# Kernel optimization log

Hardware: AMD Instinct MI355X
Metric: run time of the kernel (lower is better)

## Reference

```python
import math
import jax
import jax.numpy as jnp
from jax import lax

D_MODEL = 2048
BATCH = 2
SEQ = 4096
DEPTH = 4
DEC_BATCH = 32
DEC_SEQ = 8
PAST_LEN = 16384

N_MIXERS = 3
N_A = (DEPTH + 2) // 3
N_B = (DEPTH + 1) // 3
N_C = DEPTH // 3
RMS_EPS = 1e-6
D_FF = 5632
POOL_WINDOWS = (2, 4, 8, 16)
POOL_GROUPS = 4
POOL_GROUP_DIM = D_MODEL // POOL_GROUPS
POOL_BUF = max(POOL_WINDOWS) - 1
HEAD_DIM = 64
N_HEADS = D_MODEL // HEAD_DIM
N_KV_HEADS = 4
GQA_GROUP = N_HEADS // N_KV_HEADS
ATT_DIM = N_HEADS * HEAD_DIM
KV_DIM = N_KV_HEADS * HEAD_DIM
QKV_DIM = ATT_DIM + 2 * KV_DIM
WINDOW = 128
ATT_SCALE = HEAD_DIM ** -0.5
T5_BUCKETS = 32
T5_MAX_DISTANCE = 128
NEG_INF = -1e30
RWKV_N = 64
RWKV_HEADS = D_MODEL // RWKV_N
DECAY_LORA = 96
AAA_LORA = 96
GATE_LORA = 256
GN_EPS = 64e-5


def rms_norm(x, g):
    xf = x.astype(jnp.float32)
    y = xf * lax.rsqrt(jnp.mean(xf * xf, axis=-1, keepdims=True) + RMS_EPS)
    return (y * g).astype(x.dtype)


def swiglu(x, w_gate, w_up, w_down):
    return (jax.nn.silu(x @ w_gate) * (x @ w_up)) @ w_down


def pool_mix(u, prefix, pos0, w_pool, scale):
    B, T, D = u.shape
    xe = u if prefix is None else jnp.concatenate([prefix.astype(u.dtype), u], axis=1)
    P = xe.shape[1] - T
    cs = jnp.cumsum(xe.astype(jnp.float32), axis=1)
    cs = jnp.concatenate([jnp.zeros((B, 1, D), jnp.float32), cs], axis=1)
    hi = P + 1 + jnp.arange(T)
    pos = pos0 + jnp.arange(T)
    means = []
    for gi, w in enumerate(POOL_WINDOWS):
        cs_g = cs[..., gi * POOL_GROUP_DIM:(gi + 1) * POOL_GROUP_DIM]
        lo = jnp.maximum(hi - w, 0)
        cnt = jnp.minimum(w, pos + 1).astype(jnp.float32)
        means.append((cs_g[:, hi] - cs_g[:, lo]) / cnt[None, :, None])
    mean = jnp.stack(means, axis=2)
    diff = mean - u.reshape(B, T, POOL_GROUPS, POOL_GROUP_DIM).astype(jnp.float32)
    out = jnp.einsum('btgc,gcd->btgd', diff.astype(u.dtype), w_pool).reshape(B, T, D)
    return out * scale, xe[:, -POOL_BUF:]


def t5_bucket(dist):
    dist = jnp.maximum(dist, 0)
    exact = T5_BUCKETS // 2
    ratio = jnp.log(jnp.maximum(dist, 1).astype(jnp.float32) / exact) / math.log(T5_MAX_DISTANCE / exact)
    large = jnp.minimum(exact + (ratio * (T5_BUCKETS - exact)).astype(jnp.int32), T5_BUCKETS - 1)
    return jnp.where(dist < exact, dist, large)


def rel_bias_for(dist, rel_bias):
    b = rel_bias.astype(jnp.float32)[t5_bucket(dist)]
    return jnp.transpose(b, (2, 0, 1)).reshape(N_KV_HEADS, GQA_GROUP, *dist.shape)


def swa_qkv(u, w_qkv, b_qkv):
    B, T, _ = u.shape
    qkv = u @ w_qkv + b_qkv
    q = qkv[..., :ATT_DIM].reshape(B, T, N_KV_HEADS, GQA_GROUP, HEAD_DIM)
    k = qkv[..., ATT_DIM:ATT_DIM + KV_DIM].reshape(B, T, N_KV_HEADS, HEAD_DIM)
    v = qkv[..., ATT_DIM + KV_DIM:].reshape(B, T, N_KV_HEADS, HEAD_DIM)
    return q, k, v


def sink_attend(q, k, v, bias, valid, sinks):
    s = jnp.einsum('...qhgd,...khd->...hgqk', q, k).astype(jnp.float32) * ATT_SCALE + bias
    s = jnp.where(valid, s, NEG_INF)
    sink = sinks.astype(jnp.float32).reshape(N_KV_HEADS, GQA_GROUP, 1, 1)
    m = jnp.maximum(jnp.max(s, axis=-1, keepdims=True), sink)
    p = jnp.exp(s - m)
    p = p / (jnp.sum(p, axis=-1, keepdims=True) + jnp.exp(sink - m))
    return jnp.einsum('...hgqk,...khd->...qhgd', p.astype(v.dtype), v)


def swa_prompt(u, w_qkv, b_qkv, w_o, b_o, sinks, rel_bias):
    B, T, _ = u.shape
    q, k, v = swa_qkv(u, w_qkv, b_qkv)
    nb = T // WINDOW
    qb = q.reshape(B, nb, WINDOW, N_KV_HEADS, GQA_GROUP, HEAD_DIM)

    def band(t):
        tb = t.reshape(B, nb, WINDOW, N_KV_HEADS, HEAD_DIM)
        prev = jnp.concatenate([jnp.zeros_like(tb[:, :1]), tb[:, :-1]], axis=1)
        return jnp.concatenate([prev, tb], axis=2)

    qi = jnp.arange(WINDOW)[:, None]
    kj = jnp.arange(2 * WINDOW)[None, :]
    dist = qi + WINDOW - kj
    blk = jnp.arange(nb)[:, None, None]
    valid = (dist >= 0) & (dist < WINDOW) & ((blk > 0) | (kj >= WINDOW))
    o = sink_attend(qb, band(k), band(v), rel_bias_for(dist, rel_bias), valid[:, None, None], sinks)
    o = o.reshape(B, T, ATT_DIM) @ w_o + b_o
    return o, k[:, -WINDOW:], v[:, -WINDOW:]


def swa_sample(u, k_buf, v_buf, w_qkv, b_qkv, w_o, b_o, sinks, rel_bias):
    B, T, _ = u.shape
    q, k, v = swa_qkv(u, w_qkv, b_qkv)
    kf = jnp.concatenate([k_buf.astype(k.dtype), k], axis=1)
    vf = jnp.concatenate([v_buf.astype(v.dtype), v], axis=1)
    nbuf = k_buf.shape[1]
    qi = jnp.arange(T)[:, None]
    kj = jnp.arange(nbuf + T)[None, :]
    dist = qi + nbuf - kj
    key_pos = PAST_LEN - nbuf + kj
    valid = (dist >= 0) & (dist < WINDOW) & (key_pos >= 0)
    o = sink_attend(q, kf, vf, rel_bias_for(dist, rel_bias), valid, sinks)
    o = o.reshape(B, T, ATT_DIM) @ w_o + b_o
    return o, kf[:, -WINDOW:], vf[:, -WINDOW:]


def rwkv7_mix(u, shift_prev, wkv0, mu, w_r, w_k, w_v, w_o, w0, w1, w2, a0, a1, a2, g1, g2,
              k_k, k_a, r_k, ln_w, ln_b):
    B, T, D = u.shape
    u_prev = jnp.concatenate([shift_prev[:, None].astype(u.dtype), u[:, :-1]], axis=1)
    dx = u_prev - u
    xr, xw, xk, xv, xa, xg = (u + dx * mu[i] for i in range(6))
    r = xr @ w_r
    k = xk @ w_k
    v = xv @ w_v
    logw = -jax.nn.softplus(-(w0 + jnp.tanh(xw @ w1) @ w2).astype(jnp.float32)) - 0.5
    decay = jnp.exp(-jnp.exp(logw))
    a = jax.nn.sigmoid((a0 + (xa @ a1) @ a2).astype(jnp.float32))
    g = jax.nn.sigmoid(xg @ g1) @ g2

    def heads(t):
        return t.astype(jnp.float32).reshape(*t.shape[:-1], RWKV_HEADS, RWKV_N)

    r, k, v, decay, a = heads(r), heads(k), heads(v), heads(decay), heads(a)
    kk = k * heads(k_k)
    kk = kk / jnp.maximum(jnp.sqrt(jnp.sum(kk * kk, axis=-1, keepdims=True)), 1e-12)
    kmod = k * (1.0 + (a - 1.0) * heads(k_a))

    def step(S, inp):
        r_t, w_t, k_t, v_t, kk_t, b_t = inp
        sa = jnp.einsum('bhvk,bhk->bhv', S, -kk_t)
        S = S * w_t[:, :, None, :] + sa[..., None] * b_t[:, :, None, :] + v_t[..., None] * k_t[:, :, None, :]
        return S, jnp.einsum('bhvk,bhk->bhv', S, r_t)

    tm = lambda t: jnp.swapaxes(t, 0, 1)
    S_final, y = lax.scan(step, wkv0.astype(jnp.float32),
                          (tm(r), tm(decay), tm(kmod), tm(v), tm(kk), tm(kk * a)))
    y = tm(y)
    mean = jnp.mean(y, axis=-1, keepdims=True)
    var = jnp.mean(jnp.square(y - mean), axis=-1, keepdims=True)
    y = ((y - mean) * lax.rsqrt(var + GN_EPS)).reshape(B, T, D) * ln_w + ln_b
    y = y + (jnp.sum(r * kmod * r_k, axis=-1, keepdims=True) * v).reshape(B, T, D)
    out = (y.astype(u.dtype) * g) @ w_o
    return out, u[:, -1], S_final


def setup_inputs(seed: int = 0) -> dict:
    keys = iter(jax.random.split(jax.random.key(seed), 48))

    def nrm(shape, scale):
        return jax.random.normal(next(keys), shape, jnp.float32) * scale

    def gain(shape):
        return 1.0 + nrm(shape, 0.05)

    D = D_MODEL
    return {
        "x_prompt": nrm((BATCH, SEQ, D), 1.0),
        "x_sample": nrm((DEC_BATCH, DEC_SEQ, D), 1.0),
        "state_pool": nrm((N_A, DEC_BATCH, POOL_BUF, D), 1.0),
        "cache_win_k": nrm((N_B, DEC_BATCH, WINDOW, N_KV_HEADS, HEAD_DIM), 1.0),
        "cache_win_v": nrm((N_B, DEC_BATCH, WINDOW, N_KV_HEADS, HEAD_DIM), 1.0),
        "state_shift": nrm((N_C, DEC_BATCH, D), 1.0),
        "state_wkv": nrm((N_C, DEC_BATCH, RWKV_HEADS, RWKV_N, RWKV_N), 0.3),
        "norm_ffn1": gain((DEPTH, D)),
        "norm_mix": gain((DEPTH, D)),
        "norm_ffn2": gain((DEPTH, D)),
        "norm_final": gain((D,)),
        "ffn_w_gate": nrm((DEPTH, 2, D, D_FF), D ** -0.5),
        "ffn_w_up": nrm((DEPTH, 2, D, D_FF), D ** -0.5),
        "ffn_w_down": nrm((DEPTH, 2, D_FF, D), D_FF ** -0.5),
        "pool_w": nrm((N_A, POOL_GROUPS, POOL_GROUP_DIM, POOL_GROUP_DIM), POOL_GROUP_DIM ** -0.5),
        "pool_scale": 0.5 + nrm((N_A, D), 0.05),
        "att_w_qkv": nrm((N_B, D, QKV_DIM), D ** -0.5),
        "att_b_qkv": nrm((N_B, QKV_DIM), 0.02),
        "att_w_o": nrm((N_B, ATT_DIM, D), ATT_DIM ** -0.5),
        "att_b_o": nrm((N_B, D), 0.02),
        "att_sinks": nrm((N_B, N_HEADS), 1.0),
        "rel_bias": nrm((T5_BUCKETS, N_HEADS), 0.5),
        "rwkv_mu": jax.random.uniform(next(keys), (N_C, 6, D), jnp.float32),
        "rwkv_w_r": nrm((N_C, D, D), D ** -0.5),
        "rwkv_w_k": nrm((N_C, D, D), D ** -0.5),
        "rwkv_w_v": nrm((N_C, D, D), D ** -0.5),
        "rwkv_w_o": nrm((N_C, D, D), D ** -0.5),
        "rwkv_w0": nrm((N_C, D), 0.5),
        "rwkv_w1": nrm((N_C, D, DECAY_LORA), D ** -0.5),
        "rwkv_w2": nrm((N_C, DECAY_LORA, D), 0.5 * DECAY_LORA ** -0.5),
        "rwkv_a0": nrm((N_C, D), 0.3),
        "rwkv_a1": nrm((N_C, D, AAA_LORA), D ** -0.5),
        "rwkv_a2": nrm((N_C, AAA_LORA, D), 0.5 * AAA_LORA ** -0.5),
        "rwkv_g1": nrm((N_C, D, GATE_LORA), D ** -0.5),
        "rwkv_g2": nrm((N_C, GATE_LORA, D), GATE_LORA ** -0.5),
        "rwkv_k_k": 0.85 + nrm((N_C, D), 0.05),
        "rwkv_k_a": 1.0 + nrm((N_C, D), 0.05),
        "rwkv_r_k": nrm((N_C, RWKV_HEADS, RWKV_N), 0.1),
        "rwkv_ln_w": gain((N_C, D)),
        "rwkv_ln_b": nrm((N_C, D), 0.02),
    }


def reference(x_prompt, x_sample, state_pool, cache_win_k, cache_win_v, state_shift, state_wkv,
              norm_ffn1, norm_mix, norm_ffn2, norm_final, ffn_w_gate, ffn_w_up, ffn_w_down,
              pool_w, pool_scale, att_w_qkv, att_b_qkv, att_w_o, att_b_o, att_sinks, rel_bias,
              rwkv_mu, rwkv_w_r, rwkv_w_k, rwkv_w_v, rwkv_w_o, rwkv_w0, rwkv_w1, rwkv_w2,
              rwkv_a0, rwkv_a1, rwkv_a2, rwkv_g1, rwkv_g2, rwkv_k_k, rwkv_k_a, rwkv_r_k,
              rwkv_ln_w, rwkv_ln_b):
    xp, xs = x_prompt, x_sample
    pool_p, pool_s, wk_p, wv_p, wk_s, wv_s, sh_p, sh_s, wkv_p, wkv_s = ([] for _ in range(10))
    for l in range(DEPTH):
        j = l // N_MIXERS
        kind = l % N_MIXERS
        xp = xp + 0.5 * swiglu(rms_norm(xp, norm_ffn1[l]), ffn_w_gate[l, 0], ffn_w_up[l, 0], ffn_w_down[l, 0])
        xs = xs + 0.5 * swiglu(rms_norm(xs, norm_ffn1[l]), ffn_w_gate[l, 0], ffn_w_up[l, 0], ffn_w_down[l, 0])
        up = rms_norm(xp, norm_mix[l])
        us = rms_norm(xs, norm_mix[l])
# ... rest of the reference not shown
```

## Files before the change

kernel.hip:

```cpp
#include <hip/hip_runtime.h>
#include <cstdio>
#include <cstdint>

#ifndef N_LAUNCH_MODE
#define N_LAUNCH_MODE 0
#endif

#ifndef REP_CONV
#define REP_CONV 1
#endif
#ifndef REP_GU
#define REP_GU 1
#endif
#ifndef REP_DN
#define REP_DN 1
#endif
#ifndef REP_SCAN
#define REP_SCAN 1
#endif
#ifndef REP_CK1
#define REP_CK1 1
#endif
#ifndef REP_OTHER
#define REP_OTHER 1
// ... 7 lines not shown
typedef unsigned u32x2 __attribute__((ext_vector_type(2)));
typedef unsigned long long u64;
constexpr int KS_DN = 11, KSUB_DN = 512, KS_WO = 4, KSUB_WO = 512, KS_POOL = 2, KSUB_POOL = 256;
#ifndef XR_DN
#define XR_DN 0
#endif
#ifndef XR_WO
#define XR_WO 1
#endif
#ifndef XR_POOL
#define XR_POOL 1
#endif
#ifndef XR_LORA
#define XR_LORA 1
#endif
static_assert(XR_DN == 0, "the extra-row epilogue updates x in place (no partial slab): the down projection keeps its split-K sample sub-units, whose idle workgroups convert weights");
constexpr int KSE_DN = XR_DN ? 0 : KS_DN, KSE_WO = XR_WO ? 0 : KS_WO, KSE_POOL = XR_POOL ? 0 : KS_POOL, NP_DN = XR_DN ? 1 : KS_DN, NP_WO = XR_WO ? 1 : KS_WO, NP_POOL = XR_POOL ? 1 : KS_POOL;
constexpr float SS_SCALE = 1048576.0f, SS_INV = 1.0f / 1048576.0f;
__device__ __forceinline__ float ss_rstd(u64 v) { return 1.0f / sqrtf((float)v * (SS_INV / 2048.0f) + 1e-6f); }

constexpr int D = 2048, FF = 5632, MP = 8192, MS = 256, M = MP + MS, SEQ = 4096, NWAVES = 8, NTHREADS = 512, GRID = 256;
constexpr int NHEAD = 32, HD = 64, QKVD = 2560, DEPTH = 4;
constexpr float RMS_EPS = 1e-6f, GN_EPS = 64e-5f;
constexpr size_t O_YP = 0, O_YS = O_YP + (size_t)MP * D, O_POOLP = O_YS + (size_t)MS * D, O_POOLS = O_POOLP + 2 * 2 * 15 * D, O_WKP = O_POOLS + (size_t)2 * 32 * 15 * D,
                 O_WVP = O_WKP + 2 * 128 * 256, O_WKS = O_WVP + 2 * 128 * 256, O_WVS = O_WKS + 32 * 128 * 256, O_SHP = O_WVS + 32 * 128 * 256, O_SHS = O_SHP + 2 * D,
                 O_WKVP = O_SHS + 32 * D, O_WKVS = O_WKVP + (size_t)2 * 32 * 4096, O_END = O_WKVS + (size_t)32 * 32 * 4096;
constexpr size_t MiB = 1u << 20;
constexpr size_t WS_CTL = 0, CTL_ZERO_BYTES = 1 * MiB;
constexpr size_t WS_WGU = 2 * MiB, WGU_BYTES = (size_t)2 * FF * D * 2;
constexpr size_t WS_WD = WS_WGU + 4 * WGU_BYTES, WD_BYTES = (size_t)D * FF * 2;
constexpr size_t WS_WMIX = WS_WD + 4 * WD_BYTES;
constexpr size_t WS_X = WS_WMIX + 40 * MiB, ROWF_BYTES = (size_t)M * D * 4;
constexpr size_t WS_WMIX2 = WS_X;
static_assert(ROWF_BYTES >= 40 * MiB, "second mixer-weight region");
constexpr size_t WS_U = WS_X + ROWF_BYTES;
constexpr size_t WS_XB = WS_U + ROWF_BYTES, ROWB_BYTES = (size_t)M * D * 2;
constexpr size_t WS_BIG = WS_XB + ROWB_BYTES;
constexpr size_t WS_ACT = WS_BIG, WS_QKV = WS_BIG, WS_MIX6 = WS_BIG;
constexpr size_t WS_RKV = WS_MIX6 + 6 * ROWB_BYTES, WS_LUP = WS_RKV + 3 * ROWF_BYTES, WS_Y = WS_LUP + 3 * ROWF_BYTES, WS_HL = WS_Y + ROWF_BYTES,
                 WS_BONUS = WS_HL + (size_t)M * 768 * 2, WS_PART = WS_BONUS + 2 * MiB, WS_CKB = WS_PART + 24 * MiB, WS_XR = WS_CKB + 128 * MiB, WS_SS = WS_XR + ROWB_BYTES, WS_END = WS_SS + 1 * MiB;
static_assert((size_t)3 * M * 8 <= 1 * MiB, "SS buffers");
constexpr size_t WS_CKA = WS_MIX6;
static_assert(6 * ROWB_BYTES >= 128 * MiB, "CKA fits over MIX6");
constexpr size_t WM_POOL = 0;
constexpr size_t WM_QKV = 0, WM_AO = (size_t)QKVD * D * 2;
constexpr size_t WM_RW = 0, WM_L2 = (size_t)6912 * D * 2, WM_RO = WM_L2 + (size_t)6144 * 256 * 2;
static_assert(WM_RO + (size_t)D * D * 2 <= 40 * MiB, "mixer weights fit");
constexpr int RING_BYTES = 131072, LDS_BYTES = 163840, MISC_OFF = LDS_BYTES - 256;

constexpr int CW_BAR = 4096;

typedef __bf16 bf16x2_t __attribute__((ext_vector_type(2)));
__device__ __forceinline__ unsigned cvt_pk_bf16(float lo, float hi) { const f32x2 v = {lo, hi}; return __builtin_bit_cast(unsigned, __builtin_convertvector(v, bf16x2_t)); }
__device__ __forceinline__ float bf2f(unsigned short b) { return __uint_as_float(((unsigned)b) << 16); }
__device__ __forceinline__ f32x4 ld_bf4(const bf16_t* p) { const u32x2 w = *(const u32x2*)p; return (f32x4){__uint_as_float(w.x << 16), __uint_as_float(w.x & 0xffff0000u), __uint_as_float(w.y << 16), __uint_as_float(w.y & 0xffff0000u)}; }
__device__ __forceinline__ float wave_sum(float v) {
#pragma unroll
    for (int o = 1; o < 64; o <<= 1) v += __shfl_xor(v, o);
    return v;
}
__device__ __forceinline__ float dpp_ror(float x, int   n);
template <int N> __device__ __forceinline__ float dpp_ror_t(float x) { return __int_as_float(__builtin_amdgcn_update_dpp(0, __float_as_int(x), 0x120 + N, 0xf, 0xf, false)); }
// ... 79 lines not shown
        const long L = (long)i * G + c; if (L >= nwg) return false;
        int wgid = (int)L; { const int q = nwg / NXCD, r = nwg % NXCD, xcd = wgid % NXCD, off = wgid / NXCD; wgid = (xcd < r ? xcd * (q + 1) : r * (q + 1) + (xcd - r) * q) + off; }
        const int nig = WGM * nN, gid = wgid / nig, fm = gid * WGM, gsz = (nM - fm) < WGM ? (nM - fm) : WGM;
        pm = fm + ((wgid % nig) % gsz); pn = (wgid % nig) / gsz; return true;
    }
};
template <int MODE> struct Sched {
    Tiler T; const char* A; const char* B; int lda, ldb, nt;
    int KS, Ksub;
    __device__ __forceinline__ bool next(int i, Unit& u) const {
        int pm, pn;
        u.nt = nt; u.part = -1;
        if (KS > 0) {
            const long L = (long)i * T.G + T.c;
            if (L >= T.nwg) { const int sub = (int)(L - T.nwg); if (sub >= T.nN * KS) return false;
                pn = sub % T.nN; const int ks = sub / T.nN; u.pm = T.nM; u.pn = pn; u.nt = Ksub / BK; u.part = ks;
                size_t ao = (size_t)T.nM * BM * lda * 2 + (size_t)ks * Ksub * 2; if (MODE == 1) ao += (size_t)(pn >> 1) * 512 * 2;
                u.A = A + ao; u.B = B + (size_t)pn * BM * ldb * 2 + (size_t)ks * Ksub * 2; return true; }
        }
        if (!T.tile(i, pm, pn)) return false;
        u.pm = pm; u.pn = pn;
        size_t ao = (size_t)pm * BM * lda * 2;
        if (MODE == 1) ao += (size_t)(pn >> 1) * 512 * 2;
        if (MODE == 2) { const int slot = pn < 24 ? (pn >> 3) : (pn - 24 + 3); ao += (size_t)slot * M * D * 2; }
        if (MODE == 3) ao += (size_t)(pn >> 3) * 256 * 2;
        u.A = A + ao; u.B = B + (size_t)pn * BM * ldb * 2; return true;
    }
};

constexpr int XBASE = 8 * HALF * BK * 2 + 8192, XBUF = 4096;
template <bool ALIGN_EPI, bool SP2, bool XROWS = false, class Epi, class SchedT>
__device__ __forceinline__ void gemm_phase(LAS unsigned char* lds, const int lda, const int ldb, const SchedT& S, const Epi& E) {
    static_assert(SP2 || !XROWS, "extra rows: two-phase schedule only");
    int tid = threadIdx.x; asm volatile("" : "+v"(tid));
    const int wid = __builtin_amdgcn_readfirstlane(tid >> 6), lane = tid & 63, wr = wid >> 2, wc = wid & 3, fr = lane & 15, fq = lane >> 4;
    unsigned voffA, voffB;
    { int R, C; stage_rc(tid * 16, R, C); const int Rb = Epi::PERM ? ((R & ~31) + perm32(R & 31)) : R;
        voffA = (unsigned)(R * lda + C) * 2u; voffB = (unsigned)(Rb * ldb + C) * 2u; }
    const size_t q64voffA = (size_t)64 * lda * 2, q64voffB = (size_t)64 * ldb * 2;
    const size_t kstep = (size_t)(BK * 2);
    const size_t hstepA = (size_t)HALF * lda * 2, hstepB = (size_t)HALF * ldb * 2;
    const unsigned ldsw = (unsigned)wid * 1024u;
    const int aoff = lds_byte(wr * 64 + fr, fq * 8), boff = lds_byte(wc * 32 + fr, fq * 8);
    long xoffu = 0; int ldsx = 0;
    if constexpr (XROWS) { const int sub = wid & 1, kt = (wid >> 1) & 1;
        xoffu = (long)kt * (BK * 2) - (long)(wid >> 1) * 16 * lda * 2; ldsx = XBASE + kt * 2048 + sub * 1024; }
#define PG8_XPTR(u) ((u).A + ((size_t)(MP - (u).pm * BM) + 8 * (u).pm) * lda * 2)
// ... 621 lines not shown
#pragma unroll
                  for (int rr = 0; rr < 8; ++rr) { const int r = rq * 8 + rr + H, t = t0 + rq * 8 + rr, m = m0 + rq * 8 + rr;
                      const f32x4 u = tile[r * 128 + c4];
                      sacc += u;
                      const int cnt = t + 1 < w ? t + 1 : w;
                      const f32x4 ug = u * gv, df = sacc * gv * (1.0f / (float)cnt) - ug;
                      u32x2 wv; wv.x = cvt_pk_bf16(df.x, df.y); wv.y = cvt_pk_bf16(df.z, df.w); *(u32x2*)(F.XB + (size_t)m * D + col) = wv;
                      if (t >= SEQ - 15) *(f32x4*)(F.out + O_POOLP + ((size_t)(j * 2 + b) * 15 + (t - (SEQ - 15))) * D + col) = ug;
                      sacc -= tile[(r - H) * 128 + c4]; } }
                __syncthreads();
            }
#undef PP_LOAD
        }
    }
    zero_ss(ss_buf(F, site + 1), TID, BID); zero_ss(ss_buf(F, site + 2), TID, BID);
}

__device__ __forceinline__ void rwkv_mix_store(const Frame& F, int m, int col, const f32x4& u, const f32x4& p, const float* mu) {
    bf16_t* mix6 = (bf16_t*)(F.ws + WS_MIX6);
    const f32x4 dx = p - u;
#pragma unroll
    for (int s = 0; s < 6; ++s) { const int mi = s == 0 ? 0 : s == 1 ? 2 : s == 2 ? 3 : s == 3 ? 1 : s;
        const f32x4 o = u + dx * *(const f32x4*)(mu + (size_t)mi * D + col);
        u32x2 wv; wv.x = cvt_pk_bf16(o.x, o.y); wv.y = cvt_pk_bf16(o.z, o.w); *(u32x2*)(mix6 + ((size_t)s * M + m) * D + col) = wv; }
}
__device__ __forceinline__ void phase_rwkvmix(const Frame& F, int l, int site, int nparts) {
    PH_IDS
    const Args& a = *F.a; const int j = l / 3;
    const int gw = BID * NWAVES + WAVE, NGW = gridDim.x * NWAVES;
    const u64* SSb = ss_buf(F, site);
    const float* gain = a.in[I_NMIX] + (size_t)l * D;
    const float* mu = a.in[I_MU] + (size_t)j * 6 * D;
    f32x4 g[8];
#pragma unroll
    for (int jj = 0; jj < 8; ++jj) g[jj] = *(const f32x4*)(gain + 4 * (LANE + 64 * jj));
    if (BID < 32) {
        const int b = BID, t = WAVE, m = MP + b * 8 + t;
        RowV r; const float ss = sample_fold_row(F, m, nparts, r, LANE); row_store_x(F, m, r, ss, ss_buf(F, site), LANE, true);
        const float rstd = 1.0f / sqrtf(ss * (1.0f / D) + RMS_EPS);
        LAS float* U8 = (LAS float*)F.lds;
#pragma unroll
        for (int jj = 0; jj < 8; ++jj) { r.v[jj] = r.v[jj] * rstd * g[jj]; *(LAS f32x4*)(U8 + t * D + 4 * (LANE + 64 * jj)) = r.v[jj]; }
        __syncthreads();
#pragma unroll
        for (int jj = 0; jj < 8; ++jj) { const int col = 4 * (LANE + 64 * jj);
            const f32x4 p = t > 0 ? *(const LAS f32x4*)(U8 + (t - 1) * D + col) : *(const f32x4*)(a.in[I_SSHIFT] + ((size_t)j * 32 + b) * D + col);
            rwkv_mix_store(F, m, col, r.v[jj], p, mu);
            if (t == 7) *(f32x4*)(F.out + O_SHS + ((size_t)j * 32 + b) * D + col) = r.v[jj]; }
        __syncthreads();
    }
    for (int rb = BID; rb < MP / 32; rb += gridDim.x) {
        const int half = WAVE >> 2, wq = WAVE & 3, col = 8 * (LANE + 64 * wq);
        const int m0 = rb * 32 + 16 * half, b = m0 >> 12, t0 = m0 & 4095;
        bf16_t* mix6 = (bf16_t*)(F.ws + WS_MIX6); const bf16_t* XRp = (const bf16_t*)(F.ws + WS_XR);
        f32x4 mu6[6][2];
#pragma unroll
        for (int s6 = 0; s6 < 6; ++s6) { const int mi = s6 == 0 ? 0 : s6 == 1 ? 2 : s6 == 2 ? 3 : s6 == 3 ? 1 : s6; mu6[s6][0] = *(const f32x4*)(mu + (size_t)mi * D + col); mu6[s6][1] = *(const f32x4*)(mu + (size_t)mi * D + col + 4); }
        const f32x4 gv0 = *(const f32x4*)(gain + col), gv1 = *(const f32x4*)(gain + col + 4);
#define RM_UNPACK(w_, lo_, hi_) do { lo_ = (f32x4){__uint_as_float((w_).x << 16), __uint_as_float((w_).x & 0xffff0000u), __uint_as_float((w_).y << 16), __uint_as_float((w_).y & 0xffff0000u)}; \
        hi_ = (f32x4){__uint_as_float((w_).z << 16), __uint_as_float((w_).z & 0xffff0000u), __uint_as_float((w_).w << 16), __uint_as_float((w_).w & 0xffff0000u)}; } while (0)
        u32x4 raw[16]; float rs[16]; u32x4 rawp = (u32x4){0u, 0u, 0u, 0u}; float rsp = 0.f;
        if (t0 > 0) { rawp = *(const u32x4*)(XRp + (size_t)(m0 - 1) * D + col); rsp = ss_rstd(SSb[m0 - 1]); }
#pragma unroll
        for (int q = 0; q < 16; ++q) { raw[q] = *(const u32x4*)(XRp + (size_t)(m0 + q) * D + col); rs[q] = ss_rstd(SSb[m0 + q]); }
        f32x4 p0, p1; RM_UNPACK(rawp, p0, p1); p0 = p0 * rsp * gv0; p1 = p1 * rsp * gv1;
#pragma unroll
        for (int q = 0; q < 16; ++q) { const int m = m0 + q;
            f32x4 u0, u1; RM_UNPACK(raw[q], u0, u1); u0 = u0 * rs[q] * gv0; u1 = u1 * rs[q] * gv1;
            const f32x4 d0 = p0 - u0, d1 = p1 - u1;
#pragma unroll
            for (int s6 = 0; s6 < 6; ++s6) { const f32x4 o0 = u0 + d0 * mu6[s6][0], o1 = u1 + d1 * mu6[s6][1];
                u32x4 wv; wv.x = cvt_pk_bf16(o0.x, o0.y); wv.y = cvt_pk_bf16(o0.z, o0.w); wv.z = cvt_pk_bf16(o1.x, o1.y); wv.w = cvt_pk_bf16(o1.z, o1.w); *(u32x4*)(mix6 + ((size_t)s6 * M + m) * D + col) = wv; }
            if (t0 + q == SEQ - 1) { float* so = F.out + O_SHP + ((size_t)j * 2 + b) * D + col; *(f32x4*)so = u0; *(f32x4*)(so + 4) = u1; }
            p0 = u0; p1 = u1; }
#undef RM_UNPACK
    }
    zero_ss(ss_buf(F, site + 1), TID, BID); zero_ss(ss_buf(F, site + 2), TID, BID);
}

#ifndef GEMM_ALIGN
#define GEMM_ALIGN true
#endif
#ifndef GEMM_SP2
#define GEMM_SP2 true
#endif
constexpr int AT_KP = 144, AT_VP = 560, AT_PP = 336;
constexpr int AT_K = 0, AT_V = AT_K + 256 * AT_KP, AT_P = AT_V + 64 * AT_VP, AT_B = AT_P + 8 * 16 * AT_PP, AT_END = AT_B + 8 * 128 * 4;
static_assert(AT_END <= RING_BYTES, "attention LDS");
__device__ __forceinline__ void phase_attn(const Frame& F, int j) {
    int tid_ = threadIdx.x; asm volatile("" : "+v"(tid_)); int bid_ = blockIdx.x; asm volatile("" : "+s"(bid_));
    const int TID = tid_, LANE = tid_ & 63, WAVE = __builtin_amdgcn_readfirstlane(tid_ >> 6), BID = bid_; (void)TID; (void)LANE; (void)WAVE; (void)BID;

    const Args& a = *F.a;
    const bf16_t* QKV = (const bf16_t*)(F.ws + WS_QKV);
    LAS unsigned char* lds = F.lds;
    const int lane = LANE, g = WAVE, fr = lane & 15, fq = lane >> 4;
    for (int unit = BID; unit < 256 + 128; unit += gridDim.x) {
        const bool samp = unit >= 256;
        int b, kvh, qblk;
        if (!samp) { b = unit >> 7; kvh = (unit >> 5) & 3; qblk = unit & 31; } else { b = (unit - 256) >> 2; kvh = (unit - 256) & 3; qblk = 1; }
        __syncthreads();
        for (int i = TID; i < 8 * 128; i += NTHREADS) { const int gg = i >> 7, dist = i & 127;
            int bk = dist; if (dist >= 16) { bk = 16 + (int)(logf((float)dist * (1.0f / 16.0f)) / 2.0794415416798357f * 16.0f); bk = bk > 31 ? 31 : bk; }
            ((LAS float*)(lds + AT_B))[i] = a.in[I_RELB][bk * 32 + kvh * 8 + gg]; }
        static_assert(256 * 8 == 4 * NTHREADS, "K/V staging pieces per thread");
#pragma unroll 1
        for (int ih = 0; ih < 2; ++ih) {
        u32x4 kva[2], vva[2];
        if (!samp) {
#pragma unroll
            for (int it = 0; it < 2; ++it) { const int i = TID + (2 * ih + it) * NTHREADS, key = i >> 3, c8 = i & 7, pos = qblk * 128 - 128 + key;
                kva[it] = (u32x4){0u, 0u, 0u, 0u}; vva[it] = kva[it];
                if (pos >= 0) { const bf16_t* rp = QKV + (size_t)(b * SEQ + pos) * QKVD + D + kvh * 64 + c8 * 8; kva[it] = *(const u32x4*)rp; vva[it] = *(const u32x4*)(rp + 256); } } }
#pragma unroll
        for (int it = 0; it < 2; ++it) { const int i = TID + (2 * ih + it) * NTHREADS; const int key = i >> 3, c8 = i & 7;
            u32x4 kv = (u32x4){0u, 0u, 0u, 0u}, vv = kv;
            if (!samp) { const int pos = qblk * 128 - 128 + key;
                if (pos >= 0) { kv = kva[it]; vv = vva[it];
                    if (qblk == 31 && key >= 128) {
                        float* ok = F.out + O_WKP + (((size_t)(j * 2 + b) * 128 + (key - 128)) * 4 + kvh) * 64 + c8 * 8; float* ov = F.out + O_WVP + (ok - (F.out + O_WKP));
                        *(f32x4*)ok = (f32x4){bf2f(kv.x & 0xffff), bf2f(kv.x >> 16), bf2f(kv.y & 0xffff), bf2f(kv.y >> 16)}; *(f32x4*)(ok + 4) = (f32x4){bf2f(kv.z & 0xffff), bf2f(kv.z >> 16), bf2f(kv.w & 0xffff), bf2f(kv.w >> 16)};
                        *(f32x4*)ov = (f32x4){bf2f(vv.x & 0xffff), bf2f(vv.x >> 16), bf2f(vv.y & 0xffff), bf2f(vv.y >> 16)}; *(f32x4*)(ov + 4) = (f32x4){bf2f(vv.z & 0xffff), bf2f(vv.z >> 16), bf2f(vv.w & 0xffff), bf2f(vv.w >> 16)}; } } }
            else if (key < 136) {
                f32x4 k0, k1, v0, v1;
                if (key < 128) { const size_t o = (((size_t)(j * 32 + b) * 128 + key) * 4 + kvh) * 64 + c8 * 8;
                    k0 = *(const f32x4*)(a.in[I_CK] + o); k1 = *(const f32x4*)(a.in[I_CK] + o + 4); v0 = *(const f32x4*)(a.in[I_CV] + o); v1 = *(const f32x4*)(a.in[I_CV] + o + 4);
                    kv.x = cvt_pk_bf16(k0.x, k0.y); kv.y = cvt_pk_bf16(k0.z, k0.w); kv.z = cvt_pk_bf16(k1.x, k1.y); kv.w = cvt_pk_bf16(k1.z, k1.w);
                    vv.x = cvt_pk_bf16(v0.x, v0.y); vv.y = cvt_pk_bf16(v0.z, v0.w); vv.z = cvt_pk_bf16(v1.x, v1.y); vv.w = cvt_pk_bf16(v1.z, v1.w); }
                else { const bf16_t* rp = QKV + (size_t)(MP + b * 8 + (key - 128)) * QKVD + D + kvh * 64 + c8 * 8; kv = *(const u32x4*)rp; vv = *(const u32x4*)(rp + 256);
                    k0 = (f32x4){bf2f(kv.x & 0xffff), bf2f(kv.x >> 16), bf2f(kv.y & 0xffff), bf2f(kv.y >> 16)}; k1 = (f32x4){bf2f(kv.z & 0xffff), bf2f(kv.z >> 16), bf2f(kv.w & 0xffff), bf2f(kv.w >> 16)};
                    v0 = (f32x4){bf2f(vv.x & 0xffff), bf2f(vv.x >> 16), bf2f(vv.y & 0xffff), bf2f(vv.y >> 16)}; v1 = (f32x4){bf2f(vv.z & 0xffff), bf2f(vv.z >> 16), bf2f(vv.w & 0xffff), bf2f(vv.w >> 16)}; }
                if (key >= 8) { const size_t o = (((size_t)(j * 32 + b) * 128 + (key - 8)) * 4 + kvh) * 64 + c8 * 8;
                    *(f32x4*)(F.out + O_WKS + o) = k0; *(f32x4*)(F.out + O_WKS + o + 4) = k1; *(f32x4*)(F.out + O_WVS + o) = v0; *(f32x4*)(F.out + O_WVS + o + 4) = v1; }
            }
            *(LAS u32x4*)(lds + AT_K + key * AT_KP + c8 * 16) = kv;
            const unsigned vw[4] = {vv.x, vv.y, vv.z, vv.w};
#pragma unroll
            for (int e = 0; e < 8; ++e) *(LAS unsigned short*)(lds + AT_V + (c8 * 8 + e) * AT_VP + key * 2) = (unsigned short)(e & 1 ? vw[e >> 1] >> 16 : vw[e >> 1] & 0xffff);
        }
        }
        for (int i = TID; i < 64 * 24; i += NTHREADS) { const int dd = i / 24, kk = 256 + i % 24; *(LAS unsigned short*)(lds + AT_V + dd * AT_VP + kk * 2) = 0; }
        __syncthreads();
        const int hq = kvh * 8 + g;
        const float sink = a.in[I_SINK][j * 32 + hq];
        const LAS float* tbl = (const LAS float*)(lds + AT_B) + g * 128;
        LAS unsigned char* Pw = lds + AT_P + g * 16 * AT_PP;
        const int nqt = samp ? 1 : 8;
        for (int qt = 0; qt < nqt; ++qt) {
            int qrow; if (!samp) qrow = b * SEQ + qblk * 128 + qt * 16 + fr; else qrow = MP + b * 8 + (fr & 7);
            const bf16_t* qp = QKV + (size_t)qrow * QKVD + hq * 64 + fq * 8;
            const bf16x8 q0 = *(const bf16x8*)qp, q1 = *(const bf16x8*)(qp + 32);
            const int kb = 16 * qt;
            f32x4 sacc[9];
#pragma unroll
            for (int kt = 0; kt < 9; ++kt) { sacc[kt] = (f32x4){0.f, 0.f, 0.f, 0.f};
                const LAS unsigned char* kp = lds + AT_K + (kb + kt * 16 + fr) * AT_KP + fq * 16;
                const bf16x8 k0 = *(const LAS bf16x8*)kp, k1 = *(const LAS bf16x8*)(kp + 64);
                sacc[kt] = __builtin_amdgcn_mfma_f32_16x16x32_bf16(q0, k0, sacc[kt], 0, 0, 0);
                sacc[kt] = __builtin_amdgcn_mfma_f32_16x16x32_bf16(q1, k1, sacc[kt], 0, 0, 0); }
            float mx[4] = {-1e30f, -1e30f, -1e30f, -1e30f};
#pragma unroll
            for (int kt = 0; kt < 9; ++kt)
// ... 161 lines not shown
}
__device__ __forceinline__ void ck_st_tr(LAS unsigned char* lds, int slot, int rt, int ct, int l15, int quad, const f32x4& v) {
    u32x2 w; w.x = cvt_pk_bf16(v[0], v[1]); w.y = cvt_pk_bf16(v[2], v[3]);
    *(LAS u32x2*)(lds + slot * CK_SLOT + (ct * 16 + l15) * CK_OPP + (rt * 16 + quad * 4) * 2) = w;
}
__device__ __forceinline__ void ck_st_rm_t(LAS unsigned char* lds, int slot, int rt, int ct, int l15, int quad, const f32x4& v) {
    u32x2 w; w.x = cvt_pk_bf16(v[0], v[1]); w.y = cvt_pk_bf16(v[2], v[3]);
    *(LAS u32x2*)(lds + slot * CK_SLOT + (rt * 16 + l15) * CK_OPP + (ct * 16 + quad * 4) * 2) = w;
}
#define CK_BAR() do { asm volatile("s_waitcnt lgkmcnt(0)" ::: "memory"); __builtin_amdgcn_s_barrier(); asm volatile("" ::: "memory"); } while (0)
__device__ __forceinline__ void phase_ck1(const Frame& F, int j) {
    int tid_ = threadIdx.x; asm volatile("" : "+v"(tid_)); int bid_ = blockIdx.x; asm volatile("" : "+s"(bid_));
    const int TID = tid_, LANE = tid_ & 63, WAVE = __builtin_amdgcn_readfirstlane(tid_ >> 6), BID = bid_;
    const Args& a = *F.a;
    LAS unsigned char* lds = F.lds;
    const bf16_t* R = (const bf16_t*)(F.ws + WS_RKV); const bf16_t* Kx = R + (size_t)M * D; const bf16_t* V = Kx + (size_t)M * D;
    const float* DEC = (const float*)(F.ws + WS_LUP); const float* AIC = DEC + (size_t)M * D;
    float* BON = (float*)(F.ws + WS_BONUS);
    float* CKA = (float*)(F.ws + WS_CKA); float* CKB = (float*)(F.ws + WS_CKB);
    LAS float* F0 = (LAS float*)(lds + CK_F0); LAS float* F1 = (LAS float*)(lds + CK_F1); LAS float* TOT = (LAS float*)(lds + 8 * CK_SLOT);
    const int t = TID >> 3, cg = TID & 7;
    const int seg = TID >> 6, jj = TID & 63;
    const int l15 = LANE & 15, quad = LANE >> 4, rt = WAVE >> 1, ct0 = (WAVE & 1) * 2;
    f32x4 nr[2], nk[2], nw[2], na[2], nv[2], nkk[2], nka[2], nrk[2];
#define CK_FETCH(item_) do { const int pc_ = (item_) >> 6, c_ = (item_) & 63; const size_t base_ = (size_t)((pc_ >> 5) * SEQ + c_ * 64 + t) * D + (pc_ & 31) * 64 + cg * 8; \
        _Pragma("unroll") for (int e = 0; e < 2; ++e) { nr[e] = ld_bf4(R + base_ + 4 * e); nk[e] = ld_bf4(Kx + base_ + 4 * e); nw[e] = *(const f32x4*)(DEC + base_ + 4 * e); \
            na[e] = *(const f32x4*)(AIC + base_ + 4 * e); nv[e] = ld_bf4(V + base_ + 4 * e); \
            const size_t pb_ = (size_t)j * D + (pc_ & 31) * 64 + cg * 8 + 4 * e; nkk[e] = *(const f32x4*)(a.in[I_KK] + pb_); nka[e] = *(const f32x4*)(a.in[I_KA] + pb_); nrk[e] = *(const f32x4*)(a.in[I_RK] + pb_); } } while (0)
    CK_FETCH(BID);
    for (int it = 0; it < 16; ++it) {
        const int item = it * 256 + BID, pc = item >> 6, c = item & 63, b = pc >> 5, h = pc & 31, m0 = b * SEQ + c * 64;
        float kk[8], bb[8], km[8], rr[8], vv[8];
        { const size_t pb = (size_t)j * D + h * 64 + cg * 8;
          float n2 = 0.f, bon = 0.f;
#pragma unroll
          for (int e = 0; e < 2; ++e) {
              const f32x4 r4 = nr[e], k4 = nk[e], w4 = nw[e], a4 = na[e], v4 = nv[e];
              const f32x4 k_k = nkk[e], k_a = nka[e], r_k = nrk[e];
#pragma unroll
              for (int x = 0; x < 4; ++x) { const int i = 4 * e + x; const float kp = k4[x] * k_k[x]; kk[i] = kp; n2 += kp * kp; km[i] = k4[x] * (1.0f + (a4[x] - 1.0f) * k_a[x]); bb[i] = a4[x]; rr[i] = r4[x]; vv[i] = v4[x];
                  bon += r4[x] * km[i] * r_k[x]; F0[t * CK_FP + cg * 8 + i] = __builtin_amdgcn_logf(w4[x]); } }
          n2 = oct_sum(n2); bon = oct_sum(bon);
          const float inv = 1.0f / fmaxf(sqrtf(n2), 1e-12f);
#pragma unroll
          for (int i = 0; i < 8; ++i) { kk[i] *= inv; bb[i] *= kk[i]; }
          if (cg == 0) BON[(size_t)(m0 + t) * 32 + h] = bon; }
        if (it + 1 < 16) CK_FETCH(item + 256);
        CK_BAR();
        float xs[8];
#pragma unroll
        for (int i = 0; i < 8; ++i) { xs[i] = F0[(seg * 8 + i) * CK_FP + jj]; if (i) xs[i] += xs[i - 1]; }
        TOT[seg * 64 + jj] = xs[7];
        CK_BAR();
        { float off = 0.f;
#pragma unroll
          for (int s2 = 0; s2 < 7; ++s2) off += (s2 < seg) ? TOT[s2 * 64 + jj] : 0.f;
#pragma unroll
          for (int i = 0; i < 8; ++i) F0[(seg * 8 + i) * CK_FP + jj] = xs[i] + off; }
        CK_BAR();
        { unsigned pa[4], pbt[4], pk[4], pr[4], pkh[4];
          float av[8], bv[8], kv[8], rv[8], khv[8];
// ... 88 lines not shown
    LAS float* Sb = (LAS float*)F.lds;
    for (int i = tid_; i < 2 * 16 * SP; i += NTHREADS) Sb[i] = 0.f;
    const float* opB = CKA + (size_t)(pc * 64) * 8192 + mat * 4096 + quad * 64 + ct * 16 + l15;
    const float* opC = CKB + (size_t)(pc * 64) * 8192 + mat * 4096 + (q * 16 + quad * 4) * 64 + ct * 16 + l15;
    float nb[16]; f32x4 nc;
#pragma unroll
    for (int ks = 0; ks < 16; ++ks) nb[ks] = opB[ks * 256];
#pragma unroll
    for (int g = 0; g < 4; ++g) nc[g] = opC[g * 64];
    CK_BAR();
    f32x4 acc = (f32x4){0.f, 0.f, 0.f, 0.f};
    for (int c = 0; c < 64; ++c) {
        float bcur[16];
#pragma unroll
        for (int ks = 0; ks < 16; ++ks) bcur[ks] = nb[ks];
        acc = nc;
        if (c + 1 < 64) {
#pragma unroll
            for (int ks = 0; ks < 16; ++ks) nb[ks] = opB[(size_t)(c + 1) * 8192 + ks * 256];
#pragma unroll
            for (int g = 0; g < 4; ++g) nc[g] = opC[(size_t)(c + 1) * 8192 + g * 64];
        }
        const LAS float* sa = Sb + (c & 1) * 16 * SP + l15 * SP + quad;
        f32x4 acc1 = (f32x4){0.f, 0.f, 0.f, 0.f};
#pragma unroll
        for (int ks = 0; ks < 16; ks += 2) { acc = __builtin_amdgcn_mfma_f32_16x16x4f32(sa[4 * ks], bcur[ks], acc, 0, 0, 0); acc1 = __builtin_amdgcn_mfma_f32_16x16x4f32(sa[4 * ks + 4], bcur[ks + 1], acc1, 0, 0, 0); }
        acc += acc1;
        if (mat == 0) {
            LAS float* sn = Sb + ((c + 1) & 1) * 16 * SP + (quad * 4) * SP + ct * 16 + l15;
#pragma unroll
            for (int g = 0; g < 4; ++g) sn[g * SP] = acc[g];
        } else {
            float* yp = Y + (size_t)(b * SEQ + c * 64 + ct * 16 + l15) * D + h * 64 + q * 16 + quad * 4;
            *(f32x4*)yp = acc;
        }
        CK_BAR();
    }
    if (mat == 0) { float* fo = F.out + O_WKVP + (((size_t)b * 32 + h) * 64 + q * 16 + quad * 4) * 64 + ct * 16 + l15;
#pragma unroll
        for (int g = 0; g < 4; ++g) fo[g * 64] = acc[g]; }
}

__device__ __forceinline__ void phase_rwkvpost(const Frame& F, int j) {
    int tid_ = threadIdx.x; asm volatile("" : "+v"(tid_)); int bid_ = blockIdx.x; asm volatile("" : "+s"(bid_));
    const int TID = tid_, LANE = tid_ & 63, WAVE = __builtin_amdgcn_readfirstlane(tid_ >> 6), BID = bid_; (void)TID; (void)LANE; (void)WAVE; (void)BID;

    const Args& a = *F.a;
    const int gw = BID * NWAVES + WAVE, NGW = gridDim.x * NWAVES;
    const float* Y = (const float*)(F.ws + WS_Y); const bf16_t* V = (const bf16_t*)(F.ws + WS_RKV) + (size_t)2 * M * D; const bf16_t* G = (const bf16_t*)((const float*)(F.ws + WS_LUP) + (size_t)2 * M * D);
    const float* BON = (const float*)(F.ws + WS_BONUS);
// ... 122 lines not shown
```

Before: 5.668 ms.

## Pad mix6 slabs, reshape rwkv mix loop, and drop several prefetch/ILP tricks

Adds padding between the six mix6 activation slabs (MIXS stride) so the GEMM A-operand bases of different slots do not alias, likely to avoid cache/channel conflicts. It rewrites the rwkv token-shift mixing loop so each wave handles 4 columns over 32 rows in two 16-row batches instead of 8 columns over 16 rows. It also removes the two-stage K/V register prefetch in SWA staging, moves the per-channel k_k/k_a/r_k loads out of the chunk prefetch, and collapses the dual-accumulator MFMA chain into a single dependent chain. These reduce register pressure at the cost of some latency hiding and instruction-level parallelism.

```diff
diff --git a/kernel.hip b/kernel.hip
--- a/kernel.hip
+++ b/kernel.hip
@@ -53,6 +53,7 @@
 constexpr int D = 2048, FF = 5632, MP = 8192, MS = 256, M = MP + MS, SEQ = 4096, NWAVES = 8, NTHREADS = 512, GRID = 256;
 constexpr int NHEAD = 32, HD = 64, QKVD = 2560, DEPTH = 4;
 constexpr float RMS_EPS = 1e-6f, GN_EPS = 64e-5f;
+constexpr size_t MIXPAD = 8192 + 128, MIXS = (size_t)M * D + MIXPAD;
 constexpr size_t O_YP = 0, O_YS = O_YP + (size_t)MP * D, O_POOLP = O_YS + (size_t)MS * D, O_POOLS = O_POOLP + 2 * 2 * 15 * D, O_WKP = O_POOLS + (size_t)2 * 32 * 15 * D,
                  O_WVP = O_WKP + 2 * 128 * 256, O_WKS = O_WVP + 2 * 128 * 256, O_WVS = O_WKS + 32 * 128 * 256, O_SHP = O_WVS + 32 * 128 * 256, O_SHS = O_SHP + 2 * D,
                  O_WKVP = O_SHS + 32 * D, O_WKVS = O_WKVP + (size_t)2 * 32 * 4096, O_END = O_WKVS + (size_t)32 * 32 * 4096;
@@ -68,7 +69,7 @@
 constexpr size_t WS_XB = WS_U + ROWF_BYTES, ROWB_BYTES = (size_t)M * D * 2;
 constexpr size_t WS_BIG = WS_XB + ROWB_BYTES;
 constexpr size_t WS_ACT = WS_BIG, WS_QKV = WS_BIG, WS_MIX6 = WS_BIG;
-constexpr size_t WS_RKV = WS_MIX6 + 6 * ROWB_BYTES, WS_LUP = WS_RKV + 3 * ROWF_BYTES, WS_Y = WS_LUP + 3 * ROWF_BYTES, WS_HL = WS_Y + ROWF_BYTES,
+constexpr size_t WS_RKV = WS_MIX6 + 6 * (ROWB_BYTES + MIXPAD * 2), WS_LUP = WS_RKV + 3 * ROWF_BYTES, WS_Y = WS_LUP + 3 * ROWF_BYTES, WS_HL = WS_Y + ROWF_BYTES,
                  WS_BONUS = WS_HL + (size_t)M * 768 * 2, WS_PART = WS_BONUS + 2 * MiB, WS_CKB = WS_PART + 24 * MiB, WS_XR = WS_CKB + 128 * MiB, WS_SS = WS_XR + ROWB_BYTES, WS_END = WS_SS + 1 * MiB;
 static_assert((size_t)3 * M * 8 <= 1 * MiB, "SS buffers");
 constexpr size_t WS_CKA = WS_MIX6;
@@ -194,7 +195,7 @@
         u.pm = pm; u.pn = pn;
         size_t ao = (size_t)pm * BM * lda * 2;
         if (MODE == 1) ao += (size_t)(pn >> 1) * 512 * 2;
-        if (MODE == 2) { const int slot = pn < 24 ? (pn >> 3) : (pn - 24 + 3); ao += (size_t)slot * M * D * 2; }
+        if (MODE == 2) { const int slot = pn < 24 ? (pn >> 3) : (pn - 24 + 3); ao += (size_t)slot * MIXS * 2; }
         if (MODE == 3) ao += (size_t)(pn >> 3) * 256 * 2;
         u.A = A + ao; u.B = B + (size_t)pn * BM * ldb * 2; return true;
     }
@@ -862,7 +863,7 @@
 #pragma unroll
     for (int s = 0; s < 6; ++s) { const int mi = s == 0 ? 0 : s == 1 ? 2 : s == 2 ? 3 : s == 3 ? 1 : s;
         const f32x4 o = u + dx * *(const f32x4*)(mu + (size_t)mi * D + col);
-        u32x2 wv; wv.x = cvt_pk_bf16(o.x, o.y); wv.y = cvt_pk_bf16(o.z, o.w); *(u32x2*)(mix6 + ((size_t)s * M + m) * D + col) = wv; }
+        u32x2 wv; wv.x = cvt_pk_bf16(o.x, o.y); wv.y = cvt_pk_bf16(o.z, o.w); *(u32x2*)(mix6 + (size_t)s * MIXS + (size_t)m * D + col) = wv; }
 }
 __device__ __forceinline__ void phase_rwkvmix(const Frame& F, int l, int site, int nparts) {
     PH_IDS
@@ -890,30 +891,27 @@
         __syncthreads();
     }
     for (int rb = BID; rb < MP / 32; rb += gridDim.x) {
-        const int half = WAVE >> 2, wq = WAVE & 3, col = 8 * (LANE + 64 * wq);
-        const int m0 = rb * 32 + 16 * half, b = m0 >> 12, t0 = m0 & 4095;
-        bf16_t* mix6 = (bf16_t*)(F.ws + WS_MIX6); const bf16_t* XRp = (const bf16_t*)(F.ws + WS_XR);
-        f32x4 mu6[6][2];
-#pragma unroll
-        for (int s6 = 0; s6 < 6; ++s6) { const int mi = s6 == 0 ? 0 : s6 == 1 ? 2 : s6 == 2 ? 3 : s6 == 3 ? 1 : s6; mu6[s6][0] = *(const f32x4*)(mu + (size_t)mi * D + col); mu6[s6][1] = *(const f32x4*)(mu + (size_t)mi * D + col + 4); }
-        const f32x4 gv0 = *(const f32x4*)(gain + col), gv1 = *(const f32x4*)(gain + col + 4);
-#define RM_UNPACK(w_, lo_, hi_) do { lo_ = (f32x4){__uint_as_float((w_).x << 16), __uint_as_float((w_).x & 0xffff0000u), __uint_as_float((w_).y << 16), __uint_as_float((w_).y & 0xffff0000u)}; \
-        hi_ = (f32x4){__uint_as_float((w_).z << 16), __uint_as_float((w_).z & 0xffff0000u), __uint_as_float((w_).w << 16), __uint_as_float((w_).w & 0xffff0000u)}; } while (0)
-        u32x4 raw[16]; float rs[16]; u32x4 rawp = (u32x4){0u, 0u, 0u, 0u}; float rsp = 0.f;
-        if (t0 > 0) { rawp = *(const u32x4*)(XRp + (size_t)(m0 - 1) * D + col); rsp = ss_rstd(SSb[m0 - 1]); }
-#pragma unroll
-        for (int q = 0; q < 16; ++q) { raw[q] = *(const u32x4*)(XRp + (size_t)(m0 + q) * D + col); rs[q] = ss_rstd(SSb[m0 + q]); }
-        f32x4 p0, p1; RM_UNPACK(rawp, p0, p1); p0 = p0 * rsp * gv0; p1 = p1 * rsp * gv1;
-#pragma unroll
-        for (int q = 0; q < 16; ++q) { const int m = m0 + q;
-            f32x4 u0, u1; RM_UNPACK(raw[q], u0, u1); u0 = u0 * rs[q] * gv0; u1 = u1 * rs[q] * gv1;
-            const f32x4 d0 = p0 - u0, d1 = p1 - u1;
-#pragma unroll
-            for (int s6 = 0; s6 < 6; ++s6) { const f32x4 o0 = u0 + d0 * mu6[s6][0], o1 = u1 + d1 * mu6[s6][1];
-                u32x4 wv; wv.x = cvt_pk_bf16(o0.x, o0.y); wv.y = cvt_pk_bf16(o0.z, o0.w); wv.z = cvt_pk_bf16(o1.x, o1.y); wv.w = cvt_pk_bf16(o1.z, o1.w); *(u32x4*)(mix6 + ((size_t)s6 * M + m) * D + col) = wv; }
-            if (t0 + q == SEQ - 1) { float* so = F.out + O_SHP + ((size_t)j * 2 + b) * D + col; *(f32x4*)so = u0; *(f32x4*)(so + 4) = u1; }
-            p0 = u0; p1 = u1; }
-#undef RM_UNPACK
+        const int m0 = rb * 32, b = m0 >> 12, t0 = m0 & 4095, col = 4 * (LANE + 64 * WAVE);
+        bf16_t* mix6 = (bf16_t*)(F.ws + WS_MIX6);
+        f32x4 mu6[6];
+#pragma unroll
+        for (int s6 = 0; s6 < 6; ++s6) { const int mi = s6 == 0 ? 0 : s6 == 1 ? 2 : s6 == 2 ? 3 : s6 == 3 ? 1 : s6; mu6[s6] = *(const f32x4*)(mu + (size_t)mi * D + col); }
+        const f32x4 gv = *(const f32x4*)(gain + col);
+        f32x4 p = (f32x4){0.f, 0.f, 0.f, 0.f};
+        if (t0 > 0) p = ld_bf4((const bf16_t*)(F.ws + WS_XR) + (size_t)(m0 - 1) * D + col) * ss_rstd(SSb[m0 - 1]) * gv;
+#pragma unroll 1
+        for (int r0 = 0; r0 < 32; r0 += 16) {
+            u32x2 raw[16]; float rs[16];
+#pragma unroll
+            for (int q = 0; q < 16; ++q) { raw[q] = *(const u32x2*)((const bf16_t*)(F.ws + WS_XR) + (size_t)(m0 + r0 + q) * D + col); rs[q] = ss_rstd(SSb[m0 + r0 + q]); }
+#pragma unroll
+            for (int q = 0; q < 16; ++q) { const int rr = r0 + q, m = m0 + rr;
+                const f32x4 u = (f32x4){__uint_as_float(raw[q].x << 16), __uint_as_float(raw[q].x & 0xffff0000u), __uint_as_float(raw[q].y << 16), __uint_as_float(raw[q].y & 0xffff0000u)} * rs[q] * gv;
+                const f32x4 dx = p - u;
+#pragma unroll
+                for (int s6 = 0; s6 < 6; ++s6) { const f32x4 o = u + dx * mu6[s6]; u32x2 wv; wv.x = cvt_pk_bf16(o.x, o.y); wv.y = cvt_pk_bf16(o.z, o.w); *(u32x2*)(mix6 + (size_t)s6 * MIXS + (size_t)m * D + col) = wv; }
+                if (t0 + rr == SEQ - 1) *(f32x4*)(F.out + O_SHP + ((size_t)j * 2 + b) * D + col) = u;
+                p = u; } }
     }
     zero_ss(ss_buf(F, site + 1), TID, BID); zero_ss(ss_buf(F, site + 2), TID, BID);
 }
@@ -943,20 +941,10 @@
         for (int i = TID; i < 8 * 128; i += NTHREADS) { const int gg = i >> 7, dist = i & 127;
             int bk = dist; if (dist >= 16) { bk = 16 + (int)(logf((float)dist * (1.0f / 16.0f)) / 2.0794415416798357f * 16.0f); bk = bk > 31 ? 31 : bk; }
             ((LAS float*)(lds + AT_B))[i] = a.in[I_RELB][bk * 32 + kvh * 8 + gg]; }
-        static_assert(256 * 8 == 4 * NTHREADS, "K/V staging pieces per thread");
-#pragma unroll 1
-        for (int ih = 0; ih < 2; ++ih) {
-        u32x4 kva[2], vva[2];
-        if (!samp) {
-#pragma unroll
-            for (int it = 0; it < 2; ++it) { const int i = TID + (2 * ih + it) * NTHREADS, key = i >> 3, c8 = i & 7, pos = qblk * 128 - 128 + key;
-                kva[it] = (u32x4){0u, 0u, 0u, 0u}; vva[it] = kva[it];
-                if (pos >= 0) { const bf16_t* rp = QKV + (size_t)(b * SEQ + pos) * QKVD + D + kvh * 64 + c8 * 8; kva[it] = *(const u32x4*)rp; vva[it] = *(const u32x4*)(rp + 256); } } }
-#pragma unroll
-        for (int it = 0; it < 2; ++it) { const int i = TID + (2 * ih + it) * NTHREADS; const int key = i >> 3, c8 = i & 7;
+        for (int i = TID; i < 256 * 8; i += NTHREADS) { const int key = i >> 3, c8 = i & 7;
             u32x4 kv = (u32x4){0u, 0u, 0u, 0u}, vv = kv;
             if (!samp) { const int pos = qblk * 128 - 128 + key;
-                if (pos >= 0) { kv = kva[it]; vv = vva[it];
+                if (pos >= 0) { const bf16_t* rp = QKV + (size_t)(b * SEQ + pos) * QKVD + D + kvh * 64 + c8 * 8; kv = *(const u32x4*)rp; vv = *(const u32x4*)(rp + 256);
                     if (qblk == 31 && key >= 128) {
                         float* ok = F.out + O_WKP + (((size_t)(j * 2 + b) * 128 + (key - 128)) * 4 + kvh) * 64 + c8 * 8; float* ov = F.out + O_WVP + (ok - (F.out + O_WKP));
                         *(f32x4*)ok = (f32x4){bf2f(kv.x & 0xffff), bf2f(kv.x >> 16), bf2f(kv.y & 0xffff), bf2f(kv.y >> 16)}; *(f32x4*)(ok + 4) = (f32x4){bf2f(kv.z & 0xffff), bf2f(kv.z >> 16), bf2f(kv.w & 0xffff), bf2f(kv.w >> 16)};
@@ -977,7 +965,6 @@
             const unsigned vw[4] = {vv.x, vv.y, vv.z, vv.w};
 #pragma unroll
             for (int e = 0; e < 8; ++e) *(LAS unsigned short*)(lds + AT_V + (c8 * 8 + e) * AT_VP + key * 2) = (unsigned short)(e & 1 ? vw[e >> 1] >> 16 : vw[e >> 1] & 0xffff);
-        }
         }
         for (int i = TID; i < 64 * 24; i += NTHREADS) { const int dd = i / 24, kk = 256 + i % 24; *(LAS unsigned short*)(lds + AT_V + dd * AT_VP + kk * 2) = 0; }
         __syncthreads();
@@ -1185,11 +1172,10 @@
     const int t = TID >> 3, cg = TID & 7;
     const int seg = TID >> 6, jj = TID & 63;
     const int l15 = LANE & 15, quad = LANE >> 4, rt = WAVE >> 1, ct0 = (WAVE & 1) * 2;
-    f32x4 nr[2], nk[2], nw[2], na[2], nv[2], nkk[2], nka[2], nrk[2];
+    f32x4 nr[2], nk[2], nw[2], na[2], nv[2];
 #define CK_FETCH(item_) do { const int pc_ = (item_) >> 6, c_ = (item_) & 63; const size_t base_ = (size_t)((pc_ >> 5) * SEQ + c_ * 64 + t) * D + (pc_ & 31) * 64 + cg * 8; \
         _Pragma("unroll") for (int e = 0; e < 2; ++e) { nr[e] = ld_bf4(R + base_ + 4 * e); nk[e] = ld_bf4(Kx + base_ + 4 * e); nw[e] = *(const f32x4*)(DEC + base_ + 4 * e); \
-            na[e] = *(const f32x4*)(AIC + base_ + 4 * e); nv[e] = ld_bf4(V + base_ + 4 * e); \
-            const size_t pb_ = (size_t)j * D + (pc_ & 31) * 64 + cg * 8 + 4 * e; nkk[e] = *(const f32x4*)(a.in[I_KK] + pb_); nka[e] = *(const f32x4*)(a.in[I_KA] + pb_); nrk[e] = *(const f32x4*)(a.in[I_RK] + pb_); } } while (0)
+            na[e] = *(const f32x4*)(AIC + base_ + 4 * e); nv[e] = ld_bf4(V + base_ + 4 * e); } } while (0)
     CK_FETCH(BID);
     for (int it = 0; it < 16; ++it) {
         const int item = it * 256 + BID, pc = item >> 6, c = item & 63, b = pc >> 5, h = pc & 31, m0 = b * SEQ + c * 64;
@@ -1199,7 +1185,7 @@
 #pragma unroll
           for (int e = 0; e < 2; ++e) {
               const f32x4 r4 = nr[e], k4 = nk[e], w4 = nw[e], a4 = na[e], v4 = nv[e];
-              const f32x4 k_k = nkk[e], k_a = nka[e], r_k = nrk[e];
+              const f32x4 k_k = *(const f32x4*)(a.in[I_KK] + pb + 4 * e), k_a = *(const f32x4*)(a.in[I_KA] + pb + 4 * e), r_k = *(const f32x4*)(a.in[I_RK] + pb + 4 * e);
 #pragma unroll
               for (int x = 0; x < 4; ++x) { const int i = 4 * e + x; const float kp = k4[x] * k_k[x]; kk[i] = kp; n2 += kp * kp; km[i] = k4[x] * (1.0f + (a4[x] - 1.0f) * k_a[x]); bb[i] = a4[x]; rr[i] = r4[x]; vv[i] = v4[x];
                   bon += r4[x] * km[i] * r_k[x]; F0[t * CK_FP + cg * 8 + i] = __builtin_amdgcn_logf(w4[x]); } }
@@ -1334,10 +1320,8 @@
             for (int g = 0; g < 4; ++g) nc[g] = opC[(size_t)(c + 1) * 8192 + g * 64];
         }
         const LAS float* sa = Sb + (c & 1) * 16 * SP + l15 * SP + quad;
-        f32x4 acc1 = (f32x4){0.f, 0.f, 0.f, 0.f};
-#pragma unroll
-        for (int ks = 0; ks < 16; ks += 2) { acc = __builtin_amdgcn_mfma_f32_16x16x4f32(sa[4 * ks], bcur[ks], acc, 0, 0, 0); acc1 = __builtin_amdgcn_mfma_f32_16x16x4f32(sa[4 * ks + 4], bcur[ks + 1], acc1, 0, 0, 0); }
-        acc += acc1;
+#pragma unroll
+        for (int ks = 0; ks < 16; ++ks) acc = __builtin_amdgcn_mfma_f32_16x16x4f32(sa[4 * ks], bcur[ks], acc, 0, 0, 0);
         if (mat == 0) {
             LAS float* sn = Sb + ((c + 1) & 1) * 16 * SP + (quad * 4) * SP + ct * 16 + l15;
 #pragma unroll
```

Result: no change. 5.620 ms (-0.9%).
